# Kernel optimization log

Measured on AMD Instinct MI355X. Metric: run time of the kernel, lower is better.

The kernel has to match this reference:

```python
import math, functools
import jax, jax.numpy as jnp
from jax import lax
import numpy as np


D_MODEL = 1024
BATCH = 8
SEQ = 2048
DEPTH = 2
DEC_BATCH = 128
DEC_SEQ = 4

N_META = 16
N_EVEN = (DEPTH + 1) // 2
N_ODD = DEPTH // 2
H_A = 4
DK_A = 128
DV_A = 128
H_B = 4
DK_B = 64
DV_B = 128
GLA_RANK = 16
GLA_TAU = 16.0
LA_CHUNK = 32
D_INNER = 2 * D_MODEL
HEAD_P = 64
H_C = D_INNER // HEAD_P
D_STATE = 128
N_GROUPS = 4
D_CONV = 4
CONV_DIM = D_INNER + 2 * N_GROUPS * D_STATE
SSD_CHUNK = 64
D_FF = -(-8 * D_MODEL // (3 * 256)) * 256
EPS = 1e-6

IN_EVEN = 2 * H_A * DK_A + 2 * H_A * DV_A + 2 * H_B * DK_B + 2 * H_B * DV_B + GLA_RANK
OUT_EVEN = H_A * DV_A + H_B * DV_B
IN_ODD = D_INNER + CONV_DIM + H_C


def rmsnorm(x, w):
    xf = x.astype(jnp.float32)
    y = xf * lax.rsqrt(jnp.mean(xf * xf, axis=-1, keepdims=True) + EPS)
    return (y * w.astype(jnp.float32)).astype(x.dtype)


def run_segments(scan_fn, arrays, state, seg_lens):
    outs = []
    start = 0
    for length in seg_lens:
        o, state = scan_fn(*[a[:, start:start + length] for a in arrays], state)
        outs.append(o)
        start += length
    return jnp.concatenate(outs, axis=1), state


def gated_linear_scan(q, k, v, log_f, s0):
    f32 = jnp.float32
    b, t, h, dk = q.shape
    dv = v.shape[-1]
    c = math.gcd(t, LA_CHUNK)
    n = t // c
    qc = q.astype(f32).reshape(b, n, c, h, dk)
    kc = k.astype(f32).reshape(b, n, c, h, dk)
    vc = v.astype(f32).reshape(b, n, c, h, dv)
    cum = jnp.cumsum(log_f.astype(f32).reshape(b, n, c, h, dk), axis=2)
    last = cum[:, :, -1:]
    q_e = qc * jnp.exp(cum)
    k_e = kc * jnp.exp(-cum)
    k_end = kc * jnp.exp(last - cum)
    causal = jnp.tril(jnp.ones((c, c), dtype=bool))
    scores = jnp.where(causal, jnp.einsum('bnihk,bnjhk->bnhij', q_e, k_e), 0.0)
    o_intra = jnp.einsum('bnhij,bnjhv->bnihv', scores, vc)
    u = jnp.einsum('bnjhk,bnjhv->bnhkv', k_end, vc)
    decay = jnp.exp(last[:, :, 0])

    def step(s, inp):
        d_n, u_n = inp
        return d_n[..., None] * s + u_n, s

    s_last, s_start = lax.scan(step, s0.astype(f32), (jnp.moveaxis(decay, 1, 0), jnp.moveaxis(u, 1, 0)))
    s_start = jnp.moveaxis(s_start, 0, 1)
    o_inter = jnp.einsum('bnihk,bnhkv->bnihv', q_e, s_start)
    return (o_intra + o_inter).reshape(b, t, h, dv), s_last


def ssd_scan(x, dt, bm, cm, s0, a_neg):
    f32 = jnp.float32
    b, t, h, p = x.shape
    g, ds = bm.shape[2], bm.shape[3]
    r = h // g
    c = math.gcd(t, SSD_CHUNK)
    n = t // c
    xc = x.astype(f32).reshape(b, n, c, g, r, p)
    dtc = dt.astype(f32).reshape(b, n, c, g, r)
    bc = bm.astype(f32).reshape(b, n, c, g, ds)
    cc = cm.astype(f32).reshape(b, n, c, g, ds)
    cum = jnp.cumsum(dtc * a_neg.reshape(g, r), axis=2)
    cum_t = jnp.moveaxis(cum, 2, -1)
    diff = cum_t[..., :, None] - cum_t[..., None, :]
    causal = jnp.tril(jnp.ones((c, c), dtype=bool))
    decay_ij = jnp.exp(jnp.where(causal, diff, -jnp.inf))
    xdt = xc * dtc[..., None]
    cb = jnp.einsum('bnigs,bnjgs->bngij', cc, bc)
    y_intra = jnp.einsum('bngrij,bnjgrp->bnigrp', cb[:, :, :, None] * decay_ij, xdt)
    decay_end = jnp.exp(cum[:, :, -1:] - cum)
    u = jnp.einsum('bnjgrp,bnjgs->bngrps', xdt * decay_end[..., None], bc)
    chunk_decay = jnp.exp(cum[:, :, -1])

    def step(s, inp):
        d_n, u_n = inp
        return d_n[..., None, None] * s + u_n, s

    s_init = s0.astype(f32).reshape(b, g, r, p, ds)
    s_last, s_start = lax.scan(step, s_init, (jnp.moveaxis(chunk_decay, 1, 0), jnp.moveaxis(u, 1, 0)))
    s_start = jnp.moveaxis(s_start, 0, 1)
    y_inter = jnp.einsum('bnigs,bngrps->bnigrp', cc, s_start) * jnp.exp(cum)[..., None]
    return (y_intra + y_inter).reshape(b, t, h, p), s_last.reshape(b, h, p, ds)


def even_mixer(h, s_hgrn, s_gla, seg, lb, w_in, w_alpha_up, b_alpha, norm_a, norm_b, w_out):
    f32 = jnp.float32
    b, t, _ = h.shape
    wa_k, wa_v, wb_k, wb_v = H_A * DK_A, H_A * DV_A, H_B * DK_B, H_B * DV_B
    sizes = [wa_k, wa_k, wa_v, wa_v, wb_k, wb_k, wb_v, wb_v, GLA_RANK]
    idx = [int(v) for v in np.cumsum(sizes)[:-1]]
    qa, fa, ia, ga, qb, kb, vb, gb, alow = jnp.split(h @ w_in, idx, axis=-1)
    lbh = lb.reshape(H_A, DK_A)
    f_a = lbh + (1.0 - lbh) * jax.nn.sigmoid(fa.astype(f32).reshape(b, t, H_A, DK_A))
    o_a, s_a = run_segments(gated_linear_scan,
                            [qa.reshape(b, t, H_A, DK_A), 1.0 - f_a, ia.reshape(b, t, H_A, DV_A), jnp.log(f_a)],
                            s_hgrn, seg)
    o_a = rmsnorm(o_a, norm_a) * jax.nn.silu(ga.astype(f32).reshape(b, t, H_A, DV_A))
    log_alpha = jax.nn.log_sigmoid((alow @ w_alpha_up + b_alpha).astype(f32)) / GLA_TAU
    o_b, s_b = run_segments(gated_linear_scan,
                            [qb.reshape(b, t, H_B, DK_B) * (DK_B ** -0.5), kb.reshape(b, t, H_B, DK_B),
                             vb.reshape(b, t, H_B, DV_B), log_alpha.reshape(b, t, H_B, DK_B)],
                            s_gla, seg)
    o_b = rmsnorm(o_b, norm_b) * jax.nn.silu(gb.astype(f32).reshape(b, t, H_B, DV_B))
    o = jnp.concatenate([o_a.reshape(b, t, wa_v), o_b.reshape(b, t, wb_v)], axis=-1).astype(h.dtype)
    return o @ w_out, s_a, s_b


def odd_mixer(h, s_ssm, s_conv, seg, w_in, conv_w, conv_b, dt_bias, a_log, d_skip, norm_w, w_out):
    f32 = jnp.float32
    b, t, _ = h.shape
    z, xbc, dt = jnp.split(h @ w_in, [D_INNER, D_INNER + CONV_DIM], axis=-1)
    xpad = jnp.concatenate([s_conv.astype(xbc.dtype), xbc], axis=1)
    new_conv = xpad[:, t:]
    conv = conv_b.astype(f32) + sum(xpad[:, k:k + t].astype(f32) * conv_w[k].astype(f32) for k in range(D_CONV))
    xbc = jax.nn.silu(conv)
    xs, bm, cm = jnp.split(xbc, [D_INNER, D_INNER + N_GROUPS * D_STATE], axis=-1)
    xs = xs.reshape(b, t, H_C, HEAD_P)
    bm = bm.reshape(b, t, N_GROUPS, D_STATE)
    cm = cm.reshape(b, t, N_GROUPS, D_STATE)
    dt = jax.nn.softplus(dt.astype(f32) + dt_bias.astype(f32))
    a_neg = -jnp.exp(a_log.astype(f32))
    y, s_new = run_segments(functools.partial(ssd_scan, a_neg=a_neg), [xs, dt, bm, cm], s_ssm, seg)
    y = y + d_skip.astype(f32)[:, None] * xs
    y = y.reshape(b, t, D_INNER) * jax.nn.silu(z.astype(f32))
    y = rmsnorm(y.reshape(b, t, N_GROUPS, D_INNER // N_GROUPS), norm_w.reshape(N_GROUPS, D_INNER // N_GROUPS))
    return y.reshape(b, t, D_INNER).astype(h.dtype) @ w_out, s_new, new_conv


def swiglu(x, w_gate, w_up, w_down):
    return (jax.nn.silu(x @ w_gate) * (x @ w_up)) @ w_down


def trunk(x, seg, st_hgrn, st_gla, st_ssm, st_conv, lb_all,
          norm_mix_pre, norm_mix_post, norm_ffn_pre, norm_ffn_post,
          ev_w_in, ev_w_alpha_up, ev_b_alpha, ev_norm_a, ev_norm_b, ev_w_out,
          od_w_in, od_conv_w, od_conv_b, od_dt_bias, od_a_log, od_d_skip, od_norm, od_w_out,
          ffn_w_gate, ffn_w_up, ffn_w_down):
    new_hgrn, new_gla, new_ssm, new_conv = [], [], [], []
    for l in range(DEPTH):
        hn = rmsnorm(x, norm_mix_pre[l])
        if l % 2 == 0:
            e = l // 2
            mix, s_a, s_b = even_mixer(hn, st_hgrn[e], st_gla[e], seg, lb_all[l],
                                       ev_w_in[e], ev_w_alpha_up[e], ev_b_alpha[e],
                                       ev_norm_a[e], ev_norm_b[e], ev_w_out[e])
            new_hgrn.append(s_a)
            new_gla.append(s_b)
        else:
            o = l // 2
            mix, s_c, c_c = odd_mixer(hn, st_ssm[o], st_conv[o], seg, od_w_in[o], od_conv_w[o], od_conv_b[o],
                                      od_dt_bias[o], od_a_log[o], od_d_skip[o], od_norm[o], od_w_out[o])
            new_ssm.append(s_c)
            new_conv.append(c_c)
        x = x + rmsnorm(mix.astype(x.dtype), norm_mix_post[l])
        ff = swiglu(rmsnorm(x, norm_ffn_pre[l]), ffn_w_gate[l], ffn_w_up[l], ffn_w_down[l])
        x = x + rmsnorm(ff.astype(x.dtype), norm_ffn_post[l])
    return x, jnp.stack(new_hgrn), jnp.stack(new_gla), jnp.stack(new_ssm), jnp.stack(new_conv)


def setup_inputs(seed: int = 0) -> dict:
    key = jax.random.key(seed)
    ks = jax.random.split(key, 32)
    f32 = jnp.float32

    def nrm(k, shape, scale):
        return jax.random.normal(k, shape, f32) * scale

    def gain(k, shape):
        return 1.0 + 0.05 * jax.random.normal(k, shape, f32)

    dt0 = jnp.exp(jax.random.uniform(ks[21], (N_ODD, H_C), f32, math.log(1e-3), math.log(1e-1)))
    return {
        'x_prompt': nrm(ks[0], (BATCH, SEQ, D_MODEL), 1.0),
        'x_sample': nrm(ks[1], (DEC_BATCH, DEC_SEQ, D_MODEL), 1.0),
        'state_hgrn': nrm(ks[2], (N_EVEN, DEC_BATCH, H_A, DK_A, DV_A), 0.5),
        'state_gla': nrm(ks[3], (N_EVEN, DEC_BATCH, H_B, DK_B, DV_B), 0.5),
        'state_ssm': nrm(ks[4], (N_ODD, DEC_BATCH, H_C, HEAD_P, D_STATE), 0.5),
        'state_conv': nrm(ks[5], (N_ODD, DEC_BATCH, D_CONV - 1, CONV_DIM), 1.0),
        'meta_tokens': nrm(ks[6], (N_META, D_MODEL), 1.0),
        'hgrn_gamma': nrm(ks[7], (DEPTH + 1, H_A * DK_A), 0.5),
        'norm_mix_pre': gain(ks[8], (DEPTH, D_MODEL)),
        'norm_mix_post': gain(ks[9], (DEPTH, D_MODEL)),
        'norm_ffn_pre': gain(ks[10], (DEPTH, D_MODEL)),
        'norm_ffn_post': gain(ks[11], (DEPTH, D_MODEL)),
        'ev_w_in': nrm(ks[12], (N_EVEN, D_MODEL, IN_EVEN), D_MODEL ** -0.5),
        'ev_w_alpha_up': nrm(ks[13], (N_EVEN, GLA_RANK, H_B * DK_B), GLA_RANK ** -0.5),
        'ev_b_alpha': nrm(ks[14], (N_EVEN, H_B * DK_B), 0.1),
        'ev_norm_a': gain(ks[15], (N_EVEN, DV_A)),
        'ev_norm_b': gain(ks[16], (N_EVEN, DV_B)),
        'ev_w_out': nrm(ks[17], (N_EVEN, OUT_EVEN, D_MODEL), OUT_EVEN ** -0.5),
        'od_w_in': nrm(ks[18], (N_ODD, D_MODEL, IN_ODD), D_MODEL ** -0.5),
        'od_conv_w': nrm(ks[19], (N_ODD, D_CONV, CONV_DIM), D_CONV ** -0.5),
        'od_conv_b': nrm(ks[20], (N_ODD, CONV_DIM), 0.02),
        'od_dt_bias': dt0 + jnp.log(-jnp.expm1(-dt0)),
        'od_a_log': jnp.log(jax.random.uniform(ks[22], (N_ODD, H_C), f32, 1.0, 16.0)),
        'od_d_skip': gain(ks[23], (N_ODD, H_C)),
        'od_norm': gain(ks[24], (N_ODD, D_INNER)),
        'od_w_out': nrm(ks[25], (N_ODD, D_INNER, D_MODEL), D_INNER ** -0.5),
# ... rest of the reference not shown
```

## Files before the change

### kernel.hip

```cpp
#include <hip/hip_runtime.h>
#include <hip/hip_cooperative_groups.h>
#include <cstdio>
#include <cstdint>
namespace cg = cooperative_groups;

#ifndef ONE_LAUNCH
#define ONE_LAUNCH 1
#endif

#define DI __device__ __forceinline__
typedef unsigned short bf16_t;
typedef short bf16x8 __attribute__((ext_vector_type(8)));
typedef short s16x4 __attribute__((ext_vector_type(4)));
typedef float f32x16 __attribute__((ext_vector_type(16)));
typedef float f32x4 __attribute__((ext_vector_type(4)));
typedef float f32x2 __attribute__((ext_vector_type(2)));
typedef unsigned u32x4 __attribute__((ext_vector_type(4)));
typedef unsigned u32x2 __attribute__((ext_vector_type(2)));
typedef __bf16 bf16v2 __attribute__((ext_vector_type(2)));
#define MFMA32(a, b, c) __builtin_amdgcn_mfma_f32_32x32x16_bf16((a), (b), (c), 0, 0, 0)

constexpr int T_ALL = 17024, T_PAD = 17152, T_PROMPT = 16512, SEQP = 2064, NTHREADS = 512, HB = 256  ;
constexpr int LD_EV = 3840, LD_OD = 5376;
constexpr int HALF_LDS = 75776;
constexpr int LDS_BYTES = 2 * HALF_LDS + 32;

constexpr size_t OFF_WT_EVIN = 0;
constexpr size_t OFF_WT_EVOUT = OFF_WT_EVIN + (size_t)3840 * 1024 * 2;
constexpr size_t OFF_WT_GU = OFF_WT_EVOUT + (size_t)1024 * 1024 * 2;
constexpr size_t SZ_WT_GU1 = (size_t)5632 * 1024 * 2;
constexpr size_t OFF_WT_DN = OFF_WT_GU + 2 * SZ_WT_GU1;
constexpr size_t SZ_WT_DN1 = (size_t)1024 * 2816 * 2;
constexpr size_t OFF_WT_ODIN = OFF_WT_DN + 2 * SZ_WT_DN1;
constexpr size_t OFF_WT_ODOUT = OFF_WT_ODIN + (size_t)5376 * 1024 * 2;
constexpr size_t OFF_X = OFF_WT_ODOUT + (size_t)1024 * 2048 * 2;
constexpr size_t OFF_HN = OFF_X + (size_t)T_PAD * 1024 * 4;
constexpr size_t OFF_P = OFF_HN + (size_t)T_PAD * 1024 * 2;
constexpr size_t OFF_O = OFF_P + (size_t)T_PAD * 5376 * 2;
constexpr size_t OFF_MIX = OFF_O + (size_t)T_PAD * 2048 * 2;
constexpr size_t OFF_SSQ = OFF_MIX + (size_t)T_PAD * 1024 * 4;
constexpr size_t OFF_BAR = OFF_SSQ + (size_t)T_PAD * 16 * 4;
constexpr size_t WS_END = OFF_BAR + 16384;

constexpr size_t OUT_YP = 0;
constexpr size_t OUT_YS = 16777216;
constexpr size_t OUT_HGP = OUT_YS + 524288;
constexpr size_t OUT_GLP = OUT_HGP + 524288;
constexpr size_t OUT_SSP = OUT_GLP + 262144;
constexpr size_t OUT_CVP = OUT_SSP + 2097152;
constexpr size_t OUT_HGS = OUT_CVP + 73728;
constexpr size_t OUT_GLS = OUT_HGS + 8388608;
constexpr size_t OUT_SSS = OUT_GLS + 4194304;
constexpr size_t OUT_CVS = OUT_SSS + 33554432;

struct Params { const float* in[29]; float* out; char* ws; };

DI unsigned pk2(float lo, float hi) { f32x2 v = {lo, hi}; bf16v2 b = __builtin_convertvector(v, bf16v2); return __builtin_bit_cast(unsigned, b); }
DI float bflo(unsigned u) { return __uint_as_float(u << 16); }
DI float bfhi(unsigned u) { return __uint_as_float(u & 0xffff0000u); }
DI f32x4 ld_bf4(const bf16_t* p) { const u32x2 u = *(const u32x2*)p; return (f32x4){bflo(u[0]), bfhi(u[0]), bflo(u[1]), bfhi(u[1])}; }
DI void st_bf4(bf16_t* p, f32x4 v) { u32x2 u; u[0] = pk2(v.x, v.y); u[1] = pk2(v.z, v.w); *(u32x2*)p = u; }
DI float sigmoidf_(float x) { return __builtin_amdgcn_rcpf(1.f + __expf(-x)); }
DI float siluf_(float x) { return x * sigmoidf_(x); }
DI int crow(int r, int h) { return (r & 3) + 8 * (r >> 2) + 4 * h; }
DI bf16x8 cat8(s16x4 lo, s16x4 hi) { return __builtin_shufflevector(lo, hi, 0, 1, 2, 3, 4, 5, 6, 7); }
template <int S> DI bf16x8 pack8(const f32x16& x) {
  u32x4 p;
  p[0] = pk2(x[8 * S + 0], x[8 * S + 1]); p[1] = pk2(x[8 * S + 2], x[8 * S + 3]);
  p[2] = pk2(x[8 * S + 4], x[8 * S + 5]); p[3] = pk2(x[8 * S + 6], x[8 * S + 7]);
  return __builtin_bit_cast(bf16x8, p);
}
DI float wave_sum(float v) {
#pragma unroll
  for (int o = 1; o < 64; o <<= 1) v += __shfl_xor(v, o);
  return v;
}
DI void zero16(f32x16& a) {
#pragma unroll
  for (int i = 0; i < 16; ++i) a[i] = 0.f;
}

DI void transpose_tile(const float* __restrict__ W, int K, int N, bf16_t* Wt, int mode, int kt, int nt, float* tile, bool active) {
  const int tid = threadIdx.x & (HB - 1), k0 = kt * 64, n0 = nt * 64;
  if (active) {
    const int c = tid & 63, r0 = tid >> 6, n = n0 + c;
#pragma unroll
    for (int i = 0; i < 16; ++i) { const int k = r0 + 4 * i; tile[k * 65 + c] = (n < N) ? W[(size_t)(k0 + k) * N + n] : 0.f; }
  }
  __syncthreads();
  if (active) {
    const int nl = tid >> 2, kc = (tid & 3) * 16, n = n0 + nl;
    int drow = n;
    if (mode == 1) drow = (n >> 7) * 256 + (n & 127);
    if (mode == 2) drow = (n >> 7) * 256 + 128 + (n & 127);
    u32x4 o0, o1;
#pragma unroll
    for (int j = 0; j < 4; ++j) {
      o0[j] = pk2(tile[(kc + 2 * j) * 65 + nl], tile[(kc + 2 * j + 1) * 65 + nl]);
      o1[j] = pk2(tile[(kc + 8 + 2 * j) * 65 + nl], tile[(kc + 8 + 2 * j + 1) * 65 + nl]);
    }
    u32x4* d = (u32x4*)(Wt + (size_t)drow * K + k0 + kc);
    d[0] = o0; d[1] = o1;
  }
  __syncthreads();
}

DI void rms_row_to_bf16(const f32x4 (&v)[4], const float* __restrict__ wn, bf16_t* dst, int lane) {
  float s = 0.f;
#pragma unroll
  for (int j = 0; j < 4; ++j) s += v[j].x * v[j].x + v[j].y * v[j].y + v[j].z * v[j].z + v[j].w * v[j].w;
  const float rstd = rsqrtf(wave_sum(s) * (1.f / 1024.f) + 1e-6f);
#pragma unroll
  for (int j = 0; j < 4; ++j) {
    const f32x4 g = *(const f32x4*)(wn + 256 * j + 4 * lane);
    u32x2 o; o[0] = pk2(v[j].x * rstd * g.x, v[j].y * rstd * g.y); o[1] = pk2(v[j].z * rstd * g.z, v[j].w * rstd * g.w);
    *(u32x2*)(dst + 256 * j + 4 * lane) = o;
  }
}

DI void phase_prep(const Params& p, char* lds, int bid, int G) {
  const int half = threadIdx.x >> 8;
  float* tile = (float*)(lds + half * HALF_LDS);
  constexpr int NT_TILES = 960 + 256 + 1408 + 1408 + 1408 + 1344 + 512;
  for (int tb = bid * 2; tb < NT_TILES; tb += G * 2) {
    const int t = tb + half;
    const bool active = t < NT_TILES;
    const float* W = p.in[12]; int K = 1024, N = 3600, nnt = 60, mode = 0; bf16_t* dst = (bf16_t*)(p.ws + OFF_WT_EVIN); int r = active ? t : 0;
    if (r < 960) { }
    else if ((r -= 960) < 256) { W = p.in[17]; K = 1024; N = 1024; nnt = 16; dst = (bf16_t*)(p.ws + OFF_WT_EVOUT); }
    else if ((r -= 256) < 1408) { const int l = r / 704; r -= l * 704; W = p.in[26] + (size_t)l * 1024 * 2816; K = 1024; N = 2816; nnt = 44; mode = 1; dst = (bf16_t*)(p.ws + OFF_WT_GU + l * SZ_WT_GU1); }
    else if ((r -= 1408) < 1408) { const int l = r / 704; r -= l * 704; W = p.in[27] + (size_t)l * 1024 * 2816; K = 1024; N = 2816; nnt = 44; mode = 2; dst = (bf16_t*)(p.ws + OFF_WT_GU + l * SZ_WT_GU1); }
    else if ((r -= 1408) < 1408) { const int l = r / 704; r -= l * 704; W = p.in[28] + (size_t)l * 2816 * 1024; K = 2816; N = 1024; nnt = 16; dst = (bf16_t*)(p.ws + OFF_WT_DN + l * SZ_WT_DN1); }
    else if ((r -= 1408) < 1344) { W = p.in[18]; K = 1024; N = 5152; nnt = 84; dst = (bf16_t*)(p.ws + OFF_WT_ODIN); }
    else { r -= 1344; W = p.in[25]; K = 2048; N = 1024; nnt = 16; dst = (bf16_t*)(p.ws + OFF_WT_ODOUT); }
    const int kt = r / nnt, nt = r - kt * nnt;
    transpose_tile(W, K, N, dst, mode, kt, nt, tile, active);
  }
  const int lane = threadIdx.x & 63, w = threadIdx.x >> 6;
  bf16_t* X = (bf16_t*)(p.ws + OFF_X);
  bf16_t* HN = (bf16_t*)(p.ws + OFF_HN);
  for (int row = bid * 8 + w; row < T_ALL; row += G * 8) {
    const float* src;
    if (row < T_PROMPT) { const int b = row / SEQP, t = row - b * SEQP; src = (t < 16) ? p.in[6] + (size_t)t * 1024 : p.in[0] + ((size_t)b * 2048 + (t - 16)) * 1024; }
    else src = p.in[1] + (size_t)(row - T_PROMPT) * 1024;
    f32x4 v[4];
#pragma unroll
    for (int j = 0; j < 4; ++j) { v[j] = *(const f32x4*)(src + 256 * j + 4 * lane); st_bf4(X + (size_t)row * 1024 + 256 * j + 4 * lane, v[j]); }
    rms_row_to_bf16(v, p.in[8], HN + (size_t)row * 1024, lane);
  }
}

DI void phase_rowwise(const Params& p, const float* __restrict__ wpost, const float* __restrict__ wpre, bool final_, const float* PART, int nsplit, int bid, int G) {
  const int lane = threadIdx.x & 63, w = threadIdx.x >> 6;
  bf16_t* X = (bf16_t*)(p.ws + OFF_X);
  const bf16_t* MIX = (const bf16_t*)(p.ws + OFF_MIX);
  bf16_t* HN = (bf16_t*)(p.ws + OFF_HN);
  for (int rowa = bid * 8 + w; rowa < T_ALL; rowa += G * 16) {
    const int rowb = rowa + G * 8;
    const bool hasb = rowb < T_ALL;
    f32x4 m[2][4], x[2][4];
#pragma unroll
    for (int q = 0; q < 2; ++q) {
      const int row = q ? (hasb ? rowb : rowa) : rowa;
#pragma unroll
      for (int j = 0; j < 4; ++j) {
        if (row < 16384) m[q][j] = ld_bf4(MIX + (size_t)row * 1024 + 256 * j + 4 * lane);
        else {
          f32x4 a = {0.f, 0.f, 0.f, 0.f};
          for (int ks = 0; ks < nsplit; ++ks) a = a + *(const f32x4*)(PART + ((size_t)ks * 768 + (row - 16384)) * 1024 + 256 * j + 4 * lane);
          m[q][j] = a;
        }
        x[q][j] = ld_bf4(X + (size_t)row * 1024 + 256 * j + 4 * lane);
      }
    }
#pragma unroll
    for (int q = 0; q < 2; ++q) {
      if (q == 1 && !hasb) break;
      const int row = q ? rowb : rowa;
      float s = 0.f;
#pragma unroll
      for (int j = 0; j < 4; ++j) s += m[q][j].x * m[q][j].x + m[q][j].y * m[q][j].y + m[q][j].z * m[q][j].z + m[q][j].w * m[q][j].w;
      const float rstd = rsqrtf(wave_sum(s) * (1.f / 1024.f) + 1e-6f);
#pragma unroll
      for (int j = 0; j < 4; ++j) { const f32x4 g = *(const f32x4*)(wpost + 256 * j + 4 * lane); x[q][j] = x[q][j] + m[q][j] * rstd * g; }
      if (!final_) {
#pragma unroll
        for (int j = 0; j < 4; ++j) st_bf4(X + (size_t)row * 1024 + 256 * j + 4 * lane, x[q][j]);
        rms_row_to_bf16(x[q], wpre, HN + (size_t)row * 1024, lane);
      } else {
        float* dst = nullptr;
        if (row < T_PROMPT) { const int b = row / SEQP, t = row - b * SEQP; if (t >= 16) dst = p.out + OUT_YP + ((size_t)b * 2048 + (t - 16)) * 1024; }
        else dst = p.out + OUT_YS + (size_t)(row - T_PROMPT) * 1024;
        if (dst) {
#pragma unroll
          for (int j = 0; j < 4; ++j) *(f32x4*)(dst + 256 * j + 4 * lane) = x[q][j];
        }
      }
    }
  }
}

DI void phase_groupnorm(const Params& p, int bid, int G) {
  const int lane = threadIdx.x & 63, w = threadIdx.x >> 6;
  bf16_t* O = (bf16_t*)(p.ws + OFF_O);
  const float* SSQ = (const float*)(p.ws + OFF_SSQ);
  const float* __restrict__ nw = p.in[24];
  const int g = lane >> 4;
  for (int row = bid * 8 + w; row < T_ALL; row += G * 8) {
    const f32x4 q = *(const f32x4*)(SSQ + (size_t)row * 16 + 4 * g);
    const float rstd = rsqrtf((q.x + q.y + q.z + q.w) * (1.f / 512.f) + 1e-6f);
    bf16_t* o = O + (size_t)row * 2048 + lane * 32;
#pragma unroll
    for (int j = 0; j < 4; ++j) {
      u32x4 v = *(u32x4*)(o + 8 * j);
      const f32x4 w0 = *(const f32x4*)(nw + lane * 32 + 8 * j), w1 = *(const f32x4*)(nw + lane * 32 + 8 * j + 4);
      v[0] = pk2(bflo(v[0]) * rstd * w0.x, bfhi(v[0]) * rstd * w0.y); v[1] = pk2(bflo(v[1]) * rstd * w0.z, bfhi(v[1]) * rstd * w0.w);
      v[2] = pk2(bflo(v[2]) * rstd * w1.x, bfhi(v[2]) * rstd * w1.y); v[3] = pk2(bflo(v[3]) * rstd * w1.z, bfhi(v[3]) * rstd * w1.w);
      *(u32x4*)(o + 8 * j) = v;
    }
  }
}

namespace pg8 {
#define PG8_LAS __attribute__((address_space(3)))
typedef unsigned short bf16_t;
typedef short bf16x8 __attribute__((ext_vector_type(8)));
typedef float f32x4 __attribute__((ext_vector_type(4)));
typedef unsigned u32x4 __attribute__((ext_vector_type(4)));
constexpr int BM = 256, BK = 64, HALF = 128, HTB = HALF * BK * 2  , STAGE_BYTES = 8 * HTB, NXCD = 8, WGM = 8;

__host__ __device__ __forceinline__ int lds_byte(int r, int c) { const int st = (r >> 4) * 2 + (c >> 5), rr = r & 15, cc = c & 31, ob = rr * 64 + cc * 2; return st * 1024 + (ob ^ (((ob >> 9) & 1) << 5)); }
__host__ __device__ __forceinline__ void stage_rc(int b, int& R, int& C) { const int st = b / 1024, sb = b % 1024, swz = sb ^ (((sb >> 9) & 1) << 5); R = (st >> 1) * 16 + swz / 64; C = (st & 1) * 32 + (swz % 64) / 2; }
__host__ __device__ __forceinline__ int perm32(int rho) { const int n = rho >> 4, i = rho & 15; return 8 * (i >> 2) + 4 * n + (i & 3); }

struct Unit { int pm, pn, ks; };
struct Gemm { const bf16_t* A; const bf16_t* Bt; int M, N, K, ld; };

struct StaticOrder {
    int nM, nN, nwg, G, c;
    __host__ __device__ void init(int M, int N, int G_, int c_) { nM = M / BM; nN = N / BM; nwg = nM * nN; G = G_; c = c_; }
// ... 105 lines not shown
        for (int a = 0; a < 2; ++a)
#pragma unroll
            for (int b = 0; b < 2; ++b)
#pragma unroll
                for (int m = 0; m < 4; ++m)
#pragma unroll
                    for (int n = 0; n < 2; ++n) acc[a][b][m][n] = (f32x4){0.f, 0.f, 0.f, 0.f};
        cur = nxt; cA = nA; cB = nB; ++ui;
        if constexpr (ALIGN_EPI) { if (wr == 1) PG8_BAR; }
    }
    PG8_WAIT_V(0);
    if constexpr (!ALIGN_EPI) { if (wr == 0) PG8_BAR; }
    PG8_BAR;
    if constexpr (Epi::AFTER_DRAIN) { E.fused(acc, cur, wr, wc, fr, fq, lds, wid, lane); S.done(cur); }
#undef PG8_SA
#undef PG8_SB
#undef PG8_STAGE
#undef PG8_LDA
#undef PG8_LDB
#undef PG8_MMA
#undef PG8_WAIT_V
#undef PG8_WAIT_L
#undef PG8_BAR
#undef PG8_SCHED
}
}

struct EpiStoreBf16 {
  static constexpr bool PERM = true, AFTER_DRAIN = false;
  bf16_t* C; int ldc;
  DI void operator()(const pg8::f32x4 (&acc)[2][2][4][2], const pg8::Unit& u, int wr, int wc, int fr, int fq) const {
    const int row0 = u.pm * 256 + wr * 64 + fr, col0 = u.pn * 256 + wc * 32 + 8 * fq;
#pragma unroll
    for (int ai = 0; ai < 2; ++ai)
#pragma unroll
      for (int m = 0; m < 4; ++m) {
        bf16_t* rowp = C + (size_t)(row0 + ai * 128 + m * 16) * ldc + col0;
#pragma unroll
        for (int bj = 0; bj < 2; ++bj) {
          const pg8::f32x4 v0 = acc[ai][bj][m][0], v1 = acc[ai][bj][m][1];
          u32x4 w_; w_[0] = pk2(v0[0], v0[1]); w_[1] = pk2(v0[2], v0[3]); w_[2] = pk2(v1[0], v1[1]); w_[3] = pk2(v1[2], v1[3]);
          *(u32x4*)(rowp + bj * 128) = w_;
        }
      }
  }
};
struct EpiStoreF32 {
  static constexpr bool PERM = false, AFTER_DRAIN = false;
  float* C0; int ldc; size_t ks_stride;
  DI void operator()(const pg8::f32x4 (&acc)[2][2][4][2], const pg8::Unit& u, int wr, int wc, int fr, int fq) const {
    float* C = C0 + (size_t)u.ks * ks_stride;
    const int row0 = u.pm * 256 + wr * 64 + fr, col0 = u.pn * 256 + wc * 32 + 4 * fq;
#pragma unroll
    for (int ai = 0; ai < 2; ++ai)
#pragma unroll
      for (int m = 0; m < 4; ++m) {
        float* rowp = C + (size_t)(row0 + ai * 128 + m * 16) * ldc + col0;
#pragma unroll
        for (int bj = 0; bj < 2; ++bj)
#pragma unroll
          for (int n = 0; n < 2; ++n) *(pg8::f32x4*)(rowp + bj * 128 + n * 16) = acc[ai][bj][m][n];
      }
  }
};
struct EpiSwiglu {
  static constexpr bool PERM = true, AFTER_DRAIN = false;
  bf16_t* C; int ldc;
  DI void operator()(const pg8::f32x4 (&acc)[2][2][4][2], const pg8::Unit& u, int wr, int wc, int fr, int fq) const {
    const int row0 = u.pm * 256 + wr * 64 + fr, col0 = u.pn * 128 + wc * 32 + 8 * fq;
#pragma unroll
    for (int ai = 0; ai < 2; ++ai)
#pragma unroll
      for (int m = 0; m < 4; ++m) {
        float y[8];
#pragma unroll
        for (int n = 0; n < 2; ++n)
#pragma unroll
          for (int e = 0; e < 4; ++e) y[4 * n + e] = siluf_(acc[ai][0][m][n][e]) * acc[ai][1][m][n][e];
        u32x4 w_; w_[0] = pk2(y[0], y[1]); w_[1] = pk2(y[2], y[3]); w_[2] = pk2(y[4], y[5]); w_[3] = pk2(y[6], y[7]);
        *(u32x4*)(C + (size_t)(row0 + ai * 128 + m * 16) * ldc + col0) = w_;
      }
  }
};
template <class Epi>
DI void gemm_run(char* lds, const bf16_t* A, const bf16_t* Bt, int N, int K, const Epi& E, int vcu, int G) {
  pg8::Gemm g{A, Bt, T_PAD, N, K, K};
  pg8::StaticOrder S; S.init(T_PAD, N, G, vcu);
  pg8::gemm_phase<Epi, pg8::StaticOrder, true, true>((PG8_LAS unsigned char*)lds, g, S, E);
}
constexpr int M_MAIN = 16384;
struct SplitOrder {
  int nsplit, nitems, G, c;
  DI bool next(int i, pg8::Unit& u) const {
    const int L = i * G + c; if (L >= nitems) return false;
    const int q = L / nsplit; u.ks = L - q * nsplit; u.pm = q >> 2; u.pn = q & 3; return true;
  }
  DI void a_ready(const pg8::Unit&) const {}
  DI void done(const pg8::Unit&) const {}
};
DI void gemm_n1024(char* lds, const bf16_t* A, const bf16_t* Bt, int K, float* MIXp, float* PART, int vcu, int G) {
  {
    pg8::Gemm g{A, Bt, M_MAIN, 1024, K, K};
    pg8::StaticOrder S; S.init(M_MAIN, 1024, G, vcu);
    pg8::gemm_phase<EpiStoreBf16, pg8::StaticOrder, true, true>((PG8_LAS unsigned char*)lds, g, S, EpiStoreBf16{(bf16_t*)MIXp, 1024});
  }
  {
    const int nsplit = K >> 8;
    pg8::Gemm g{A + (size_t)M_MAIN * K, Bt, 768, 1024, 256, K};
    SplitOrder S{nsplit, 12 * nsplit, G, (vcu + 128) % G};
    pg8::gemm_phase<EpiStoreF32, SplitOrder, true, true>((PG8_LAS unsigned char*)lds, g, S, EpiStoreF32{PART, 1024, (size_t)768 * 1024});
  }
}

constexpr int L_QE = 0, L_KE = 8704, L_QI = 17408, L_G = 26112, L_KENDT = 34816, L_VT = 45056, L_DEC = 55296, L_TOT = 55808, L_SSQ = 57856;
constexpr int RS = 272, TS = 80;

template <int DK>
DI void pc_core(char* lds, f32x16 (&S)[DK / 32], f32x16& o, const int w, const int r32, const int h) {
  const char* QE = lds + L_QE + r32 * RS;
  const char* KE = lds + L_KE + r32 * RS;
  const char* QI = lds + L_QI + r32 * RS;
  f32x16 sc; zero16(sc);
#pragma unroll
  for (int s = 0; s < DK / 16; ++s) {
    const bf16x8 a = *(const bf16x8*)(KE + s * 32 + h * 16);
    const bf16x8 b = *(const bf16x8*)(QE + s * 32 + h * 16);
    sc = MFMA32(a, b, sc);
  }
#pragma unroll
  for (int r = 0; r < 16; ++r) if (crow(r, h) > r32) sc[r] = 0.f;
  const bf16x8 scb0 = pack8<0>(sc), scb1 = pack8<1>(sc);
  zero16(o);
#pragma unroll
  for (int kt = 0; kt < DK / 32; ++kt) {
    {
      const bf16x8 a = pack8<0>(S[kt]);
      const s16x4 lo = *(const s16x4*)(QI + (32 * kt + 4 * h) * 2), hi = *(const s16x4*)(QI + (32 * kt + 8 + 4 * h) * 2);
      o = MFMA32(a, cat8(lo, hi), o);
    }
    {
      const bf16x8 a = pack8<1>(S[kt]);
      const s16x4 lo = *(const s16x4*)(QI + (32 * kt + 16 + 4 * h) * 2), hi = *(const s16x4*)(QI + (32 * kt + 24 + 4 * h) * 2);
      o = MFMA32(a, cat8(lo, hi), o);
    }
  }
  const char* VTr = lds + L_VT + (32 * w + r32) * TS;
  {
    const s16x4 lo = *(const s16x4*)(VTr + (4 * h) * 2), hi = *(const s16x4*)(VTr + (8 + 4 * h) * 2);
    o = MFMA32(cat8(lo, hi), scb0, o);
  }
  {
    const s16x4 lo = *(const s16x4*)(VTr + (16 + 4 * h) * 2), hi = *(const s16x4*)(VTr + (24 + 4 * h) * 2);
    o = MFMA32(cat8(lo, hi), scb1, o);
  }
  const float* DEC = (const float*)(lds + L_DEC);
#pragma unroll
  for (int kt = 0; kt < DK / 32; ++kt)
#pragma unroll
    for (int g = 0; g < 4; ++g) {
      const f32x4 d = *(const f32x4*)(DEC + 32 * kt + 8 * g + 4 * h);
      S[kt][4 * g] *= d.x; S[kt][4 * g + 1] *= d.y; S[kt][4 * g + 2] *= d.z; S[kt][4 * g + 3] *= d.w;
    }
#pragma unroll
  for (int s = 0; s < 2; ++s) {
    const bf16x8 b = *(const bf16x8*)(VTr + s * 32 + h * 16);
#pragma unroll
    for (int kt = 0; kt < DK / 32; ++kt) {
      const bf16x8 a = *(const bf16x8*)(lds + L_KENDT + (32 * kt + r32) * TS + s * 32 + h * 16);
      S[kt] = MFMA32(a, b, S[kt]);
    }
  }
}

constexpr int NSC = 8;
DI int sc_beg(int sc) { return sc == 0 ? 0 : 16 + 256 * sc; }
DI int sc_end(int sc) { return 16 + 256 * (sc + 1); }
constexpr size_t SCR_HG_U = 0;
constexpr size_t SCR_GL_U = SCR_HG_U + (size_t)8 * 4 * 7 * 16384;
constexpr size_t SCR_HG_D = SCR_GL_U + (size_t)8 * 4 * 7 * 8192;
constexpr size_t SCR_GL_D = SCR_HG_D + (size_t)8 * 4 * 7 * 128;
constexpr size_t SCR_SS_U = 0;
constexpr size_t SCR_SS_D = SCR_SS_U + (size_t)8 * 32 * 7 * 8192;

template <int TYPE, bool SO>
DI void scan_even_job(const Params& p, char* lds, const int head, const int row0, const int ntok, const float* s_in, float* s_out, float* d_out) {
  constexpr int DK = TYPE == 0 ? 128 : 64;
  constexpr int KC = DK / 64;
  const int tid = threadIdx.x & (HB - 1), c = tid & 63, w = tid >> 6, r32 = c & 31, h = c >> 5;
// ... 600 lines not shown
#define XB_XGEN(j)  (2304 + 64 * (j))
#define XB_TOP      3328
#define XB_TOPGEN   3392
#define XCD_BAR_WORDS 3456
#define XB_SPIN_CAP (1u << 20)
#define LAS __attribute__((address_space(3)))
DI unsigned xb_ld(unsigned* p) { return __hip_atomic_load(p, __ATOMIC_RELAXED, __HIP_MEMORY_SCOPE_AGENT); }
DI unsigned xb_add(unsigned* p, unsigned v) { return __hip_atomic_fetch_add(p, v, __ATOMIC_RELAXED, __HIP_MEMORY_SCOPE_AGENT); }
DI unsigned xb_xcc_id() { return (unsigned)__builtin_amdgcn_s_getreg((3 << 11) | 20) & 0xFu; }
#define XB_SPIN(cond, bar) do { unsigned _sp = 0; while (cond) { __builtin_amdgcn_s_sleep(1); \
    if ((++_sp & 255u) == 0u) { if (xb_ld(&(bar)[XB_TMO])) break; if (_sp > XB_SPIN_CAP) { atomicAdd(&(bar)[XB_TMO], 1u); break; } } } } while (0)
struct XcdBarrier { unsigned* bar; unsigned x; volatile LAS unsigned* st; };
DI XcdBarrier xcd_barrier_post(unsigned* bar, volatile LAS unsigned* st) {
  XcdBarrier b; b.bar = bar; b.x = xb_xcc_id(); b.st = st;
  if (threadIdx.x == 0) (void)xb_add(&bar[XB_XCNT(b.x)], 1u);
  return b;
}
DI void xcd_barrier_complete(unsigned* bar, unsigned x, unsigned& nloc, unsigned& nx) {
  const unsigned G = gridDim.x * gridDim.y * gridDim.z;
  unsigned sum, cnt, mine, sp = 0u;
  for (;;) {
    sum = 0u; cnt = 0u; mine = 0u;
#pragma unroll
    for (unsigned j = 0; j < 16; ++j) { const unsigned c = xb_ld(&bar[XB_XCNT(j)]); sum += c; cnt += (c > 0u) ? 1u : 0u; mine = (j == x) ? c : mine; }
    if (sum == G) break;
    __builtin_amdgcn_s_sleep(1);
    if ((++sp & 255u) == 0u) { if (xb_ld(&bar[XB_TMO])) break; if (sp > XB_SPIN_CAP) { atomicAdd(&bar[XB_TMO], 1u); break; } }
  }
  nloc = mine > 0u ? mine : 1u; nx = cnt > 0u ? cnt : 1u;
}
DI void xcd_barrier(const XcdBarrier& b) {
  asm volatile("s_waitcnt vmcnt(0)" ::: "memory");
  __syncthreads();
  if (threadIdx.x == 0) {
    unsigned* bar = b.bar;
    __builtin_amdgcn_s_waitcnt(0);
    unsigned nloc = b.st[0], nx = b.st[1];
    if (nloc == 0u) { xcd_barrier_complete(bar, b.x, nloc, nx); b.st[0] = nloc; b.st[1] = nx; }
    const unsigned old = xb_add(&bar[XB_XSUB(b.x)], 1u);
    const unsigned gen = old / nloc;
    if (old + 1u == (gen + 1u) * nloc) {
      __builtin_amdgcn_fence(__ATOMIC_RELEASE, "agent");
      asm volatile("s_waitcnt vmcnt(0)" ::: "memory");
      const unsigned og = xb_add(&bar[XB_TOP], 1u);
      const unsigned tg = og / nx;
      if (og + 1u == (tg + 1u) * nx) xb_add(&bar[XB_TOPGEN], 1u);
      else XB_SPIN(xb_ld(&bar[XB_TOPGEN]) == tg, bar);
      __builtin_amdgcn_fence(__ATOMIC_ACQUIRE, "agent");
      xb_add(&bar[XB_XGEN(b.x)], 1u);
      asm volatile("s_waitcnt vmcnt(0)" ::: "memory");
    } else {
      XB_SPIN(xb_ld(&bar[XB_XGEN(b.x)]) == gen, bar);
      __builtin_amdgcn_fence(__ATOMIC_ACQUIRE, "agent");
      asm volatile("s_waitcnt vmcnt(0)" ::: "memory");
    }
  }
  __syncthreads();
}

constexpr int N_PHASES = 21;
#ifndef ONLY_PHASE
#define ONLY_PHASE -1
#endif
#define PHASE(k, body) do { if ((ONLY_PHASE < 0 || ONLY_PHASE == (k)) && ph_lo <= (k) && (k) <= ph_hi) { body; } if (ph_lo <= (k) && (k) < ph_hi) xcd_barrier(xb); } while (0)

__global__ void __launch_bounds__(NTHREADS, 2) fwd_mega(Params p, int ph_lo, int ph_hi) {
  extern __shared__ __attribute__((aligned(16))) char lds[];
  cg::grid_group grid = cg::this_grid();
  const int G = gridDim.x, bid = blockIdx.x;
  if (ph_lo > 1000) grid.sync();
  volatile LAS unsigned* xst = (volatile LAS unsigned*)(lds + 2 * HALF_LDS);
  if (threadIdx.x == 0) { xst[0] = 0u; xst[1] = 0u; }
  __syncthreads();
  XcdBarrier xb = xcd_barrier_post((unsigned*)(p.ws + OFF_BAR), xst);
  bf16_t* HN = (bf16_t*)(p.ws + OFF_HN);
  bf16_t* Pb = (bf16_t*)(p.ws + OFF_P);
  bf16_t* Ob = (bf16_t*)(p.ws + OFF_O);
  float* MIX = (float*)(p.ws + OFF_MIX);
  PHASE(0, phase_prep(p, lds, bid, G));
  PHASE(1, gemm_run(lds, HN, (const bf16_t*)(p.ws + OFF_WT_EVIN), LD_EV, 1024, EpiStoreBf16{Pb, LD_EV}, bid, G));
  PHASE(2, phase_scan_even_a(p, lds, bid, G));
  PHASE(3, phase_scan_even_c(p, bid, G));
  PHASE(4, phase_scan_even_b(p, lds, bid, G));
  PHASE(5, gemm_n1024(lds, Ob, (const bf16_t*)(p.ws + OFF_WT_EVOUT), 1024, MIX, (float*)Pb, bid, G));
  PHASE(6, phase_rowwise(p, p.in[9], p.in[10], false, (const float*)Pb, 4, bid, G));
  PHASE(7, gemm_run(lds, HN, (const bf16_t*)(p.ws + OFF_WT_GU), 5632, 1024, EpiSwiglu{Pb, 2816}, bid, G));
  PHASE(8, gemm_n1024(lds, Pb, (const bf16_t*)(p.ws + OFF_WT_DN), 2816, MIX, (float*)Ob, bid, G));
  PHASE(9, phase_rowwise(p, p.in[11], p.in[8] + 1024, false, (const float*)Ob, 11, bid, G));
  PHASE(10, gemm_run(lds, HN, (const bf16_t*)(p.ws + OFF_WT_ODIN), LD_OD, 1024, EpiStoreBf16{Pb, LD_OD}, bid, G));
  PHASE(11, phase_conv(p, bid, G));
  PHASE(12, phase_scan_odd_a(p, lds, bid, G));
  PHASE(13, phase_scan_odd_c(p, bid, G));
  PHASE(14, phase_scan_odd_b(p, lds, bid, G));
  PHASE(15, phase_groupnorm(p, bid, G));
  PHASE(16, gemm_n1024(lds, Ob, (const bf16_t*)(p.ws + OFF_WT_ODOUT), 2048, MIX, (float*)Pb, bid, G));
  PHASE(17, phase_rowwise(p, p.in[9] + 1024, p.in[10] + 1024, false, (const float*)Pb, 8, bid, G));
  PHASE(18, gemm_run(lds, HN, (const bf16_t*)(p.ws + OFF_WT_GU + SZ_WT_GU1), 5632, 1024, EpiSwiglu{Pb, 2816}, bid, G));
  PHASE(19, gemm_n1024(lds, Pb, (const bf16_t*)(p.ws + OFF_WT_DN + SZ_WT_DN1), 2816, MIX, (float*)Ob, bid, G));
  PHASE(20, phase_rowwise(p, p.in[11] + 1024, nullptr, true, (const float*)Ob, 11, bid, G));
}

extern "C" void kernel_launch(void* const* d_in, const int* in_sizes, int n_in, void* d_out, int out_size, void* d_ws, size_t ws_size, hipStream_t stream) {
  static int grid_blocks = 0;
  if (!grid_blocks) {
    int dev = 0, cus = 0, per_cu = 0;
    hipGetDevice(&dev);
    hipDeviceGetAttribute(&cus, hipDeviceAttributeMultiprocessorCount, dev);
    hipFuncSetAttribute((const void*)fwd_mega, hipFuncAttributeMaxDynamicSharedMemorySize, LDS_BYTES);
    hipOccupancyMaxActiveBlocksPerMultiprocessor(&per_cu, (const void*)fwd_mega, NTHREADS, LDS_BYTES);
    if (per_cu < 1) per_cu = 1;
    if (per_cu > 1) per_cu = 1;
    grid_blocks = cus * per_cu;
    if (ws_size < WS_END) fprintf(stderr, "kernel_launch: workspace too small: %zu < %zu\n", ws_size, (size_t)WS_END);
  }
  Params p{};
  for (int i = 0; i < 29; ++i) p.in[i] = (const float*)d_in[i];
  p.out = (float*)d_out;
  p.ws = (char*)d_ws;
  (void)hipMemsetAsync((char*)d_ws + OFF_BAR, 0, XCD_BAR_WORDS * 4, stream);
#if ONE_LAUNCH
  int lo = 0, hi = N_PHASES - 1;
  void* args[] = {&p, &lo, &hi};
  hipError_t e = hipLaunchCooperativeKernel((const void*)fwd_mega, dim3(grid_blocks), dim3(NTHREADS), args, LDS_BYTES, stream);
  if (e != hipSuccess) fprintf(stderr, "cooperative launch failed: %s (grid %d)\n", hipGetErrorString(e), grid_blocks);
#else
  for (int ph = 0; ph < N_PHASES; ++ph) {
    int lo = ph, hi = ph;
    void* args[] = {&p, &lo, &hi};
    hipError_t e = hipLaunchCooperativeKernel((const void*)fwd_mega, dim3(grid_blocks), dim3(NTHREADS), args, LDS_BYTES, stream);
    if (e != hipSuccess) fprintf(stderr, "launch failed: %s (grid %d)\n", hipGetErrorString(e), grid_blocks);
  }
#endif
}
```

Measured before the change: 1.684 ms.

## Fuse residual add and sandwich RMSNorm into the N=1024 GEMM epilogue

For the 16384 main rows of three output/down GEMMs, the epilogue now computes per-row sums of squares, exchanges partial sums across the four N-tiles of a row block through global atomics and spin-wait counters, then applies the post-norm, residual add and next pre-norm in registers, writing X and HN directly. The MIX round trip and the separate rowwise pass for those rows are removed; the rowwise phase now only handles the split-K tail rows. This brings inter-block spin waits inside GEMM tiles (with a timeout flag), which can stall when tiles of the same row block are scheduled far apart, and it grows the memset of counter state.

```diff
diff --git a/kernel.hip b/kernel.hip
--- a/kernel.hip
+++ b/kernel.hip
@@ -24,6 +24,7 @@
 constexpr int LD_EV = 3840, LD_OD = 5376;
 constexpr int HALF_LDS = 75776;
 constexpr int LDS_BYTES = 2 * HALF_LDS + 32;
+constexpr int M_MAIN = 16384;
 
 constexpr size_t OFF_WT_EVIN = 0;
 constexpr size_t OFF_WT_EVOUT = OFF_WT_EVIN + (size_t)3840 * 1024 * 2;
@@ -40,7 +41,11 @@
 constexpr size_t OFF_MIX = OFF_O + (size_t)T_PAD * 2048 * 2;
 constexpr size_t OFF_SSQ = OFF_MIX + (size_t)T_PAD * 1024 * 4;
 constexpr size_t OFF_BAR = OFF_SSQ + (size_t)T_PAD * 16 * 4;
-constexpr size_t WS_END = OFF_BAR + 16384;
+constexpr size_t OFF_CNT = OFF_BAR + 16384;
+constexpr size_t SZ_CNT_SET = 64 * 256;
+constexpr size_t OFF_XB = OFF_CNT + 8 * SZ_CNT_SET;
+constexpr size_t SZ_XB_SET = (size_t)64 * 256 * 4 * 4;
+constexpr size_t WS_END = OFF_XB + 8 * SZ_XB_SET;
 
 constexpr size_t OUT_YP = 0;
 constexpr size_t OUT_YS = 16777216;
@@ -150,12 +155,12 @@
   }
 }
 
-DI void phase_rowwise(const Params& p, const float* __restrict__ wpost, const float* __restrict__ wpre, bool final_, const float* PART, int nsplit, int bid, int G) {
+DI void phase_rowwise(const Params& p, const float* __restrict__ wpost, const float* __restrict__ wpre, bool final_, const float* PART, int nsplit, int row_begin, int bid, int G) {
   const int lane = threadIdx.x & 63, w = threadIdx.x >> 6;
   bf16_t* X = (bf16_t*)(p.ws + OFF_X);
   const bf16_t* MIX = (const bf16_t*)(p.ws + OFF_MIX);
   bf16_t* HN = (bf16_t*)(p.ws + OFF_HN);
-  for (int rowa = bid * 8 + w; rowa < T_ALL; rowa += G * 16) {
+  for (int rowa = row_begin + bid * 8 + w; rowa < T_ALL; rowa += G * 16) {
     const int rowb = rowa + G * 8;
     const bool hasb = rowb < T_ALL;
     f32x4 m[2][4], x[2][4];
@@ -427,13 +432,140 @@
       }
   }
 };
+
+struct RowSumExchange {
+  float* xbuf; unsigned* cnt; unsigned* tmo;
+  DI void run(const float (&part)[2][4], const pg8::Unit& u, int wr, int wc, int fr, int fq, char* lds, float* S, int wid, int lane) const {
+    float* P = (float*)lds;
+    if (fq == 0) {
+#pragma unroll
+      for (int ai = 0; ai < 2; ++ai)
+#pragma unroll
+        for (int m = 0; m < 4; ++m) P[(ai * 128 + wr * 64 + m * 16 + fr) * 4 + wc] = part[ai][m];
+    }
+    __syncthreads();
+    const int row = wid * 32 + (lane & 31);
+    if (lane < 32) {
+      const f32x4 a = *(const f32x4*)(P + row * 4);
+      __hip_atomic_store(xbuf + ((size_t)u.pm * 256 + row) * 4 + u.pn, (a.x + a.y) + (a.z + a.w), __ATOMIC_RELAXED, __HIP_MEMORY_SCOPE_AGENT);
+    }
+    asm volatile("s_waitcnt vmcnt(0)" ::: "memory");
+    if (lane == 0) __hip_atomic_fetch_add(cnt + 64 * u.pm, 1u, __ATOMIC_RELAXED, __HIP_MEMORY_SCOPE_AGENT);
+    if (wid == 0) {
+      unsigned it = 0;
+      while ((unsigned)__builtin_amdgcn_readfirstlane(__hip_atomic_load(cnt + 64 * u.pm, __ATOMIC_RELAXED, __HIP_MEMORY_SCOPE_AGENT)) < 32u) {
+        __builtin_amdgcn_s_sleep(2);
+        if (++it > (1u << 21)) { if (lane == 0) __hip_atomic_store(tmo, 1u, __ATOMIC_RELAXED, __HIP_MEMORY_SCOPE_AGENT); break; }
+      }
+      __builtin_amdgcn_fence(__ATOMIC_ACQUIRE, "agent");
+    }
+    asm volatile("s_waitcnt vmcnt(0) lgkmcnt(0)" ::: "memory");
+    __syncthreads();
+    if (lane < 32) {
+      const float* slot = xbuf + ((size_t)u.pm * 256 + row) * 4;
+      float t = 0.f;
+#pragma unroll
+      for (int k = 0; k < 4; ++k) t += __hip_atomic_load(slot + k, __ATOMIC_RELAXED, __HIP_MEMORY_SCOPE_AGENT);
+      S[row] = t;
+    }
+    __syncthreads();
+  }
+};
+template <bool FINAL>
+struct EpiResNorm {
+  static constexpr bool PERM = true, AFTER_DRAIN = true;
+  bf16_t* X; bf16_t* HN; const float* wpost; const float* wpre; float* yout;
+  float* xbuf; unsigned* cnt; unsigned* tmo;
+  DI void operator()(const pg8::f32x4 (&)[2][2][4][2], const pg8::Unit&, int, int, int, int) const {}
+  DI static void ssq_rows(const pg8::f32x4 (&acc)[2][2][4][2], float (&part)[2][4]) {
+#pragma unroll
+    for (int ai = 0; ai < 2; ++ai)
+#pragma unroll
+      for (int m = 0; m < 4; ++m) {
+        float q = 0.f;
+#pragma unroll
+        for (int bj = 0; bj < 2; ++bj)
+#pragma unroll
+          for (int n = 0; n < 2; ++n) { const pg8::f32x4 v = acc[ai][bj][m][n]; q += (v[0] * v[0] + v[1] * v[1]) + (v[2] * v[2] + v[3] * v[3]); }
+        q += __shfl_xor(q, 16); q += __shfl_xor(q, 32);
+        part[ai][m] = q;
+      }
+  }
+  DI void fused(pg8::f32x4 (&acc)[2][2][4][2], const pg8::Unit& u, int wr, int wc, int fr, int fq, PG8_LAS unsigned char* ldsl, int wid, int lane) const {
+    char* lds = (char*)ldsl;
+    float* S1 = (float*)(lds + 4096);
+    float* S2 = (float*)(lds + 5120);
+    float part[2][4];
+    ssq_rows(acc, part);
+    RowSumExchange{xbuf, cnt, tmo}.run(part, u, wr, wc, fr, fq, lds, S1, wid, lane);
+#pragma unroll
+    for (int ai = 0; ai < 2; ++ai)
+#pragma unroll
+      for (int m = 0; m < 4; ++m) {
+        if (m == 0) __builtin_amdgcn_sched_barrier(0);
+        const int rl = ai * 128 + wr * 64 + m * 16 + fr;
+        const float r1 = rsqrtf(S1[rl] * (1.f / 1024.f) + 1e-6f);
+        const bf16_t* xrow = X + (size_t)(u.pm * 256 + rl) * 1024;
+#pragma unroll
+        for (int bj = 0; bj < 2; ++bj) {
+          const int c8 = u.pn * 256 + bj * 128 + wc * 32 + 8 * fq;
+          const u32x4 xr = *(const u32x4*)(xrow + c8);
+          const f32x4 g0 = *(const f32x4*)(wpost + c8), g1 = *(const f32x4*)(wpost + c8 + 4);
+          const f32x4 x0 = {bflo(xr[0]), bfhi(xr[0]), bflo(xr[1]), bfhi(xr[1])}, x1 = {bflo(xr[2]), bfhi(xr[2]), bflo(xr[3]), bfhi(xr[3])};
+          acc[ai][bj][m][0] = x0 + acc[ai][bj][m][0] * r1 * g0;
+          acc[ai][bj][m][1] = x1 + acc[ai][bj][m][1] * r1 * g1;
+        }
+      }
+    if (FINAL) {
+#pragma unroll
+      for (int ai = 0; ai < 2; ++ai)
+#pragma unroll
+        for (int m = 0; m < 4; ++m) {
+          __builtin_amdgcn_sched_barrier(0);
+          const int row = u.pm * 256 + ai * 128 + wr * 64 + m * 16 + fr;
+          const int b = row / SEQP, t = row - b * SEQP;
+          if (t >= 16) {
+            float* dst = yout + ((size_t)b * 2048 + (t - 16)) * 1024;
+#pragma unroll
+            for (int bj = 0; bj < 2; ++bj)
+#pragma unroll
+              for (int n = 0; n < 2; ++n) *(f32x4*)(dst + u.pn * 256 + bj * 128 + wc * 32 + 8 * fq + 4 * n) = acc[ai][bj][m][n];
+          }
+        }
+      return;
+    }
+    ssq_rows(acc, part);
+    RowSumExchange{xbuf + SZ_XB_SET / 4, cnt + SZ_CNT_SET / 4, tmo}.run(part, u, wr, wc, fr, fq, lds, S2, wid, lane);
+#pragma unroll
+    for (int ai = 0; ai < 2; ++ai)
+#pragma unroll
+      for (int m = 0; m < 4; ++m) {
+        if (m == 0) __builtin_amdgcn_sched_barrier(0);
+        const int rl = ai * 128 + wr * 64 + m * 16 + fr;
+        const float r2 = rsqrtf(S2[rl] * (1.f / 1024.f) + 1e-6f);
+        bf16_t* xrow = X + (size_t)(u.pm * 256 + rl) * 1024;
+        bf16_t* hrow = HN + (size_t)(u.pm * 256 + rl) * 1024;
+#pragma unroll
+        for (int bj = 0; bj < 2; ++bj) {
+          const int c8 = u.pn * 256 + bj * 128 + wc * 32 + 8 * fq;
+          const f32x4 g0 = *(const f32x4*)(wpre + c8), g1 = *(const f32x4*)(wpre + c8 + 4);
+          const pg8::f32x4 v0 = acc[ai][bj][m][0], v1 = acc[ai][bj][m][1];
+          u32x4 xo, ho;
+          xo[0] = pk2(v0[0], v0[1]); xo[1] = pk2(v0[2], v0[3]); xo[2] = pk2(v1[0], v1[1]); xo[3] = pk2(v1[2], v1[3]);
+          const pg8::f32x4 h0 = v0 * r2 * g0, h1 = v1 * r2 * g1;
+          ho[0] = pk2(h0[0], h0[1]); ho[1] = pk2(h0[2], h0[3]); ho[2] = pk2(h1[0], h1[1]); ho[3] = pk2(h1[2], h1[3]);
+          *(u32x4*)(xrow + c8) = xo;
+          *(u32x4*)(hrow + c8) = ho;
+        }
+      }
+  }
+};
 template <class Epi>
 DI void gemm_run(char* lds, const bf16_t* A, const bf16_t* Bt, int N, int K, const Epi& E, int vcu, int G) {
   pg8::Gemm g{A, Bt, T_PAD, N, K, K};
   pg8::StaticOrder S; S.init(T_PAD, N, G, vcu);
   pg8::gemm_phase<Epi, pg8::StaticOrder, true, true>((PG8_LAS unsigned char*)lds, g, S, E);
 }
-constexpr int M_MAIN = 16384;
 struct SplitOrder {
   int nsplit, nitems, G, c;
   DI bool next(int i, pg8::Unit& u) const {
@@ -443,12 +575,27 @@
   DI void a_ready(const pg8::Unit&) const {}
   DI void done(const pg8::Unit&) const {}
 };
-DI void gemm_n1024(char* lds, const bf16_t* A, const bf16_t* Bt, int K, float* MIXp, float* PART, int vcu, int G) {
+DI void gemm_n1024_plain(char* lds, const bf16_t* A, const bf16_t* Bt, int K, float* MIXp, float* PART, int vcu, int G) {
   {
     pg8::Gemm g{A, Bt, M_MAIN, 1024, K, K};
     pg8::StaticOrder S; S.init(M_MAIN, 1024, G, vcu);
     pg8::gemm_phase<EpiStoreBf16, pg8::StaticOrder, true, true>((PG8_LAS unsigned char*)lds, g, S, EpiStoreBf16{(bf16_t*)MIXp, 1024});
   }
+  {
+    const int nsplit = K >> 8;
+    pg8::Gemm g{A + (size_t)M_MAIN * K, Bt, 768, 1024, 256, K};
+    SplitOrder S{nsplit, 12 * nsplit, G, (vcu + 128) % G};
+    pg8::gemm_phase<EpiStoreF32, SplitOrder, true, true>((PG8_LAS unsigned char*)lds, g, S, EpiStoreF32{PART, 1024, (size_t)768 * 1024});
+  }
+}
+template <bool FINAL>
+DI void gemm_n1024(char* lds, const bf16_t* A, const bf16_t* Bt, int K, const EpiResNorm<FINAL>& E, float* PART, int vcu, int G) {
+  {
+    pg8::Gemm g{A, Bt, M_MAIN, 1024, K, K};
+    pg8::StaticOrder S; S.init(M_MAIN, 1024, G, vcu);
+    pg8::gemm_phase<EpiResNorm<FINAL>, pg8::StaticOrder, false, true>((PG8_LAS unsigned char*)lds, g, S, E);
+  }
+  __syncthreads();
   {
     const int nsplit = K >> 8;
     pg8::Gemm g{A + (size_t)M_MAIN * K, Bt, 768, 1024, 256, K};
@@ -1215,22 +1362,22 @@
   PHASE(2, phase_scan_even_a(p, lds, bid, G));
   PHASE(3, phase_scan_even_c(p, bid, G));
   PHASE(4, phase_scan_even_b(p, lds, bid, G));
-  PHASE(5, gemm_n1024(lds, Ob, (const bf16_t*)(p.ws + OFF_WT_EVOUT), 1024, MIX, (float*)Pb, bid, G));
-  PHASE(6, phase_rowwise(p, p.in[9], p.in[10], false, (const float*)Pb, 4, bid, G));
+  PHASE(5, gemm_n1024<false>(lds, Ob, (const bf16_t*)(p.ws + OFF_WT_EVOUT), 1024, EpiResNorm<false>{(bf16_t*)(p.ws + OFF_X), (bf16_t*)(p.ws + OFF_HN), p.in[9], p.in[10], nullptr, (float*)(p.ws + OFF_XB) + 0 * (SZ_XB_SET / 4), (unsigned*)(p.ws + OFF_CNT) + 0 * (SZ_CNT_SET / 4), (unsigned*)(p.ws + OFF_BAR) + 64}, (float*)Pb, bid, G));
+  PHASE(6, phase_rowwise(p, p.in[9], p.in[10], false, (const float*)Pb, 4, M_MAIN, bid, G));
   PHASE(7, gemm_run(lds, HN, (const bf16_t*)(p.ws + OFF_WT_GU), 5632, 1024, EpiSwiglu{Pb, 2816}, bid, G));
-  PHASE(8, gemm_n1024(lds, Pb, (const bf16_t*)(p.ws + OFF_WT_DN), 2816, MIX, (float*)Ob, bid, G));
-  PHASE(9, phase_rowwise(p, p.in[11], p.in[8] + 1024, false, (const float*)Ob, 11, bid, G));
+  PHASE(8, gemm_n1024<false>(lds, Pb, (const bf16_t*)(p.ws + OFF_WT_DN), 2816, EpiResNorm<false>{(bf16_t*)(p.ws + OFF_X), (bf16_t*)(p.ws + OFF_HN), p.in[11], p.in[8] + 1024, nullptr, (float*)(p.ws + OFF_XB) + 2 * (SZ_XB_SET / 4), (unsigned*)(p.ws + OFF_CNT) + 2 * (SZ_CNT_SET / 4), (unsigned*)(p.ws + OFF_BAR) + 64}, (float*)Ob, bid, G));
+  PHASE(9, phase_rowwise(p, p.in[11], p.in[8] + 1024, false, (const float*)Ob, 11, M_MAIN, bid, G));
   PHASE(10, gemm_run(lds, HN, (const bf16_t*)(p.ws + OFF_WT_ODIN), LD_OD, 1024, EpiStoreBf16{Pb, LD_OD}, bid, G));
   PHASE(11, phase_conv(p, bid, G));
   PHASE(12, phase_scan_odd_a(p, lds, bid, G));
   PHASE(13, phase_scan_odd_c(p, bid, G));
   PHASE(14, phase_scan_odd_b(p, lds, bid, G));
   PHASE(15, phase_groupnorm(p, bid, G));
-  PHASE(16, gemm_n1024(lds, Ob, (const bf16_t*)(p.ws + OFF_WT_ODOUT), 2048, MIX, (float*)Pb, bid, G));
-  PHASE(17, phase_rowwise(p, p.in[9] + 1024, p.in[10] + 1024, false, (const float*)Pb, 8, bid, G));
+  PHASE(16, gemm_n1024<false>(lds, Ob, (const bf16_t*)(p.ws + OFF_WT_ODOUT), 2048, EpiResNorm<false>{(bf16_t*)(p.ws + OFF_X), (bf16_t*)(p.ws + OFF_HN), p.in[9] + 1024, p.in[10] + 1024, nullptr, (float*)(p.ws + OFF_XB) + 4 * (SZ_XB_SET / 4), (unsigned*)(p.ws + OFF_CNT) + 4 * (SZ_CNT_SET / 4), (unsigned*)(p.ws + OFF_BAR) + 64}, (float*)Pb, bid, G));
+  PHASE(17, phase_rowwise(p, p.in[9] + 1024, p.in[10] + 1024, false, (const float*)Pb, 8, M_MAIN, bid, G));
   PHASE(18, gemm_run(lds, HN, (const bf16_t*)(p.ws + OFF_WT_GU + SZ_WT_GU1), 5632, 1024, EpiSwiglu{Pb, 2816}, bid, G));
-  PHASE(19, gemm_n1024(lds, Pb, (const bf16_t*)(p.ws + OFF_WT_DN + SZ_WT_DN1), 2816, MIX, (float*)Ob, bid, G));
-  PHASE(20, phase_rowwise(p, p.in[11] + 1024, nullptr, true, (const float*)Ob, 11, bid, G));
+  PHASE(19, gemm_n1024_plain(lds, Pb, (const bf16_t*)(p.ws + OFF_WT_DN + SZ_WT_DN1), 2816, MIX, (float*)Ob, bid, G));
+  PHASE(20, phase_rowwise(p, p.in[11] + 1024, nullptr, true, (const float*)Ob, 11, 0, bid, G));
 }
 
 extern "C" void kernel_launch(void* const* d_in, const int* in_sizes, int n_in, void* d_out, int out_size, void* d_ws, size_t ws_size, hipStream_t stream) {
@@ -1250,7 +1397,7 @@
   for (int i = 0; i < 29; ++i) p.in[i] = (const float*)d_in[i];
   p.out = (float*)d_out;
   p.ws = (char*)d_ws;
-  (void)hipMemsetAsync((char*)d_ws + OFF_BAR, 0, XCD_BAR_WORDS * 4, stream);
+  (void)hipMemsetAsync((char*)d_ws + OFF_BAR, 0, 16384 + 8 * SZ_CNT_SET, stream);
 #if ONE_LAUNCH
   int lo = 0, hi = N_PHASES - 1;
   void* args[] = {&p, &lo, &hi};
```

Result: no change. 1.654 ms (-1.8%).
